# Kernel optimization log

Measured on AMD Instinct MI355X. Metric: run time of the kernel, lower is better.

## Reference

```python
"""Hybrid decoder block with parallel head groups (Hymba-style integration).

Each layer: sandwich-normalised single mixer sub-layer whose mixing width is split
into two head groups fed by ONE combined input projection:
  group A: chunked causal gMLP spatial gating (8 heads x 128 ch, chunks of 128 positions)
  group B: Griffin RG-LRU (width-4 causal depthwise conv + real-gated linear recurrence,
           8 block-diagonal gate blocks of 128 ch)
Each branch is multiplied by its own SiLU gate path (Mamba-block widening), RMS-normalised
per branch (Hymba branch norm / scale), concatenated and sent through ONE output projection.
After the post-norm residual add, a Gemma-3n style per-layer input embedding p[l] is
projected to D_MODEL, gated by sigmoid(W h), and added to the residual.

Inputs:  x (BATCH, SEQ, D_MODEL), p (DEPTH, BATCH, SEQ, 256), per-layer weights stacked on DEPTH.
Output:  (BATCH, SEQ, D_MODEL).
"""
import jax, jax.numpy as jnp
from jax import lax

D_MODEL = 2048
BATCH = 4
SEQ = 8192
DEPTH = 1

D_MIX = D_MODEL
D_GMLP = D_MIX // 2
D_LRU = D_MIX - D_GMLP
CHUNK = 128
GMLP_HEAD_DIM = 128
N_GMLP_HEADS = D_GMLP // GMLP_HEAD_DIM
LRU_BLOCK = 128
N_LRU_BLOCKS = D_LRU // LRU_BLOCK
CONV_WIDTH = 4
LRU_C = 8.0
D_PLE = 256
EPS = 1e-6
D_IN_PROJ = 3 * D_GMLP + 2 * D_LRU


def rmsnorm(x, g):
    xf = x.astype(jnp.float32)
    y = xf * lax.rsqrt(jnp.mean(xf * xf, axis=-1, keepdims=True) + EPS)
    return (y * g.astype(jnp.float32)).astype(x.dtype)


def layernorm(x, g, b):
    xf = x.astype(jnp.float32)
    mu = jnp.mean(xf, axis=-1, keepdims=True)
    xc = xf - mu
    y = xc * lax.rsqrt(jnp.mean(xc * xc, axis=-1, keepdims=True) + EPS)
    return (y * g.astype(jnp.float32) + b.astype(jnp.float32)).astype(x.dtype)


def gmlp_branch(u, v, ln_g, ln_b, w_s, b_s):
    bsz, s, _ = v.shape
    u = jax.nn.gelu(u)
    v = layernorm(jax.nn.gelu(v), ln_g, ln_b)
    vc = v.reshape(bsz, s // CHUNK, CHUNK, N_GMLP_HEADS, GMLP_HEAD_DIM)
    causal = jnp.tril(jnp.ones((CHUNK, CHUNK), dtype=bool))
    w = jnp.where(causal[None], w_s, jnp.zeros_like(w_s))
    mixed = jnp.einsum('hts,bcshd->bcthd', w, vc) + jnp.transpose(b_s)[None, None, :, :, None]
    return u * mixed.reshape(bsz, s, D_GMLP)


def _lin_rec_combine(left, right):
    a_l, b_l = left
    a_r, b_r = right
    return a_l * a_r, a_r * b_l + b_r


def rglru_branch(xb, conv_w, conv_b, w_a, b_a, w_x, b_x, lam):
    bsz, s, c = xb.shape
    xc = lax.conv_general_dilated(
        xb, conv_w, window_strides=(1,), padding=[(CONV_WIDTH - 1, 0)],
        dimension_numbers=('NWC', 'WIO', 'NWC'), feature_group_count=c) + conv_b
    xh = xc.reshape(bsz, s, N_LRU_BLOCKS, LRU_BLOCK)
    r = jax.nn.sigmoid(jnp.einsum('bshi,hij->bshj', xh, w_a) + b_a).reshape(bsz, s, c)
    i = jax.nn.sigmoid(jnp.einsum('bshi,hij->bshj', xh, w_x) + b_x).reshape(bsz, s, c)
    log_a = -LRU_C * r.astype(jnp.float32) * jax.nn.softplus(-lam.astype(jnp.float32))
    a = jnp.exp(log_a)
    mult = jnp.sqrt(-jnp.expm1(2.0 * log_a))
    is_first = (jnp.arange(s) == 0)[None, :, None]
    mult = jnp.where(is_first, jnp.ones_like(mult), mult)
    bt = mult * (i * xc).astype(jnp.float32)
    _, h = lax.associative_scan(_lin_rec_combine, (a, bt), axis=1)
    return h.astype(xb.dtype)


def setup_inputs(seed: int = 0) -> dict:
    key = jax.random.key(seed)
    ks = jax.random.split(key, 24)
    f32 = jnp.float32
    n = lambda k, shape, scale: jax.random.normal(k, shape, f32) * scale
    gain = lambda k, shape: 1.0 + 0.01 * jax.random.normal(k, shape, f32)
    x = jax.random.normal(ks[0], (BATCH, SEQ, D_MODEL), f32)
    p = jax.random.normal(ks[1], (DEPTH, BATCH, SEQ, D_PLE), f32)
    pre_g = gain(ks[2], (DEPTH, D_MODEL))
    w_in = n(ks[3], (DEPTH, D_MODEL, D_IN_PROJ), D_MODEL ** -0.5)
    gmlp_ln_g = gain(ks[4], (DEPTH, D_GMLP))
    gmlp_ln_b = n(ks[5], (DEPTH, D_GMLP), 0.01)
    gmlp_ws = n(ks[6], (DEPTH, N_GMLP_HEADS, CHUNK, CHUNK), CHUNK ** -0.5)
    gmlp_bs = gain(ks[7], (DEPTH, N_GMLP_HEADS, CHUNK))
    conv_w = n(ks[8], (DEPTH, CONV_WIDTH, 1, D_LRU), CONV_WIDTH ** -0.5)
    conv_b = n(ks[9], (DEPTH, D_LRU), 0.01)
    w_a = n(ks[10], (DEPTH, N_LRU_BLOCKS, LRU_BLOCK, LRU_BLOCK), LRU_BLOCK ** -0.5)
    b_a = n(ks[11], (DEPTH, N_LRU_BLOCKS, LRU_BLOCK), 0.01)
    w_x = n(ks[12], (DEPTH, N_LRU_BLOCKS, LRU_BLOCK, LRU_BLOCK), LRU_BLOCK ** -0.5)
    b_x = n(ks[13], (DEPTH, N_LRU_BLOCKS, LRU_BLOCK), 0.01)
    a0 = jax.random.uniform(ks[14], (DEPTH, D_LRU), f32, 0.9, 0.999)
    s0 = a0 ** (1.0 / LRU_C)
    lam = jnp.log(s0) - jnp.log1p(-s0)
    gmlp_out_g = gain(ks[15], (DEPTH, D_GMLP))
    lru_out_g = gain(ks[16], (DEPTH, D_LRU))
    w_out = n(ks[17], (DEPTH, D_MIX, D_MODEL), D_MIX ** -0.5)
    post_g = gain(ks[18], (DEPTH, D_MODEL))
    w_pe = n(ks[19], (DEPTH, D_PLE, D_MODEL), D_PLE ** -0.5)
    w_pg = n(ks[20], (DEPTH, D_MODEL, D_MODEL), D_MODEL ** -0.5)
    return {"x": x, "p": p, "pre_g": pre_g, "w_in": w_in, "gmlp_ln_g": gmlp_ln_g,
            "gmlp_ln_b": gmlp_ln_b, "gmlp_ws": gmlp_ws, "gmlp_bs": gmlp_bs,
            "conv_w": conv_w, "conv_b": conv_b, "w_a": w_a, "b_a": b_a, "w_x": w_x,
            "b_x": b_x, "lam": lam, "gmlp_out_g": gmlp_out_g, "lru_out_g": lru_out_g,
            "w_out": w_out, "post_g": post_g, "w_pe": w_pe, "w_pg": w_pg}


def reference(x, p, pre_g, w_in, gmlp_ln_g, gmlp_ln_b, gmlp_ws, gmlp_bs, conv_w, conv_b,
              w_a, b_a, w_x, b_x, lam, gmlp_out_g, lru_out_g, w_out, post_g, w_pe, w_pg):
    h = x
    splits = [D_GMLP, 2 * D_GMLP, 3 * D_GMLP, 3 * D_GMLP + D_LRU]
    for l in range(DEPTH):
        hn = rmsnorm(h, pre_g[l])
        z = hn @ w_in[l]
        u, v, gate_a, xb, gate_b = jnp.split(z, splits, axis=-1)
        ya = gmlp_branch(u, v, gmlp_ln_g[l], gmlp_ln_b[l], gmlp_ws[l], gmlp_bs[l]) * jax.nn.silu(gate_a)
        yb = rglru_branch(xb, conv_w[l], conv_b[l], w_a[l], b_a[l], w_x[l], b_x[l], lam[l]) * jax.nn.silu(gate_b)
        y = jnp.concatenate([rmsnorm(ya, gmlp_out_g[l]), rmsnorm(yb, lru_out_g[l])], axis=-1)
        h = h + rmsnorm(y @ w_out[l], post_g[l])
        h = h + (p[l] @ w_pe[l]) * jax.nn.sigmoid(h @ w_pg[l])
    return h
```

## Files before the change

### kernel.hip

```cpp
#define MK_N_LAUNCHES 1
#include <hip/hip_runtime.h>
#include <hip/hip_cooperative_groups.h>
#include <cstdio>
#include <cstdint>
namespace cg = cooperative_groups;
namespace pg8 {
#define PG8_LAS __attribute__((address_space(3)))
typedef unsigned short bf16_t;
typedef short bf16x8 __attribute__((ext_vector_type(8)));
typedef float f32x4 __attribute__((ext_vector_type(4)));
typedef unsigned u32x4 __attribute__((ext_vector_type(4)));
constexpr int BM = 256, BK = 64, HALF = 128, HTB = HALF * BK * 2  , STAGE_BYTES = 8 * HTB, NXCD = 8, WGM = 8;

__host__ __device__ __forceinline__ int lds_byte(int r, int c) { const int st = (r >> 4) * 2 + (c >> 5), rr = r & 15, cc = c & 31, ob = rr * 64 + cc * 2; return st * 1024 + (ob ^ (((ob >> 9) & 1) << 5)); }
__host__ __device__ __forceinline__ void stage_rc(int b, int& R, int& C) { const int st = b / 1024, sb = b % 1024, swz = sb ^ (((sb >> 9) & 1) << 5); R = (st >> 1) * 16 + swz / 64; C = (st & 1) * 32 + (swz % 64) / 2; }
__host__ __device__ __forceinline__ int perm32(int rho) { const int n = rho >> 4, i = rho & 15; return 8 * (i >> 2) + 4 * n + (i & 3); }

struct Unit { int pm, pn; };
struct Gemm { const bf16_t* A; const bf16_t* Bt; int M, N, K; };

struct StaticOrder {
    int nM, nN, nwg, G, c;
    __host__ __device__ void init(int M, int N, int G_, int c_) { nM = M / BM; nN = N / BM; nwg = nM * nN; G = G_; c = c_; }
    __host__ __device__ bool next(int i, Unit& u) const {
        const long L = (long)i * G + c; if (L >= nwg) return false;
        int wgid = (int)L; { const int q = nwg / NXCD, r = nwg % NXCD, xcd = wgid % NXCD, off = wgid / NXCD; wgid = (xcd < r ? xcd * (q + 1) : r * (q + 1) + (xcd - r) * q) + off; }
        const int nig = WGM * nN, gid = wgid / nig, fm = gid * WGM, gsz = (nM - fm) < WGM ? (nM - fm) : WGM;
        u.pm = fm + ((wgid % nig) % gsz); u.pn = (wgid % nig) / gsz; return true;
    }
    __device__ __forceinline__ void a_ready(const Unit&) const {}
    __device__ __forceinline__ void done(const Unit&) const {}
};

__device__ __forceinline__ unsigned cvt_pk_bf16(float lo, float hi) { unsigned r; asm volatile("v_cvt_pk_bf16_f32 %0, %1, %2" : "=v"(r) : "v"(lo), "v"(hi)); return r; }
typedef float f32x2 __attribute__((ext_vector_type(2)));
typedef unsigned u32x2 __attribute__((ext_vector_type(2)));
__device__ __forceinline__ float fast_sigmoid(float x) { return __builtin_amdgcn_rcpf(1.0f + __expf(-x)); }

struct EpiPlain {
    static constexpr bool PERM = true, AFTER_DRAIN = false;
    bf16_t* O; int ldc;
    __device__ __forceinline__ void operator()(const f32x4 (&acc)[2][2][4][2], const Unit& u, int wr, int wc, int fr, int fq) const {
        const int row0 = u.pm * BM + wr * 64 + fr, col0 = u.pn * BM + wc * 32 + 8 * fq;
#pragma unroll
        for (int ai = 0; ai < 2; ++ai)
#pragma unroll
            for (int m = 0; m < 4; ++m) { bf16_t* rowp = O + (size_t)(row0 + ai * HALF + m * 16) * ldc + col0;
#pragma unroll
                for (int bj = 0; bj < 2; ++bj) { const f32x4 v0 = acc[ai][bj][m][0], v1 = acc[ai][bj][m][1];
                    u32x4 w; w.x = cvt_pk_bf16(v0[0], v0[1]); w.y = cvt_pk_bf16(v0[2], v0[3]); w.z = cvt_pk_bf16(v1[0], v1[1]); w.w = cvt_pk_bf16(v1[2], v1[3]);
                    *(u32x4*)(rowp + bj * HALF) = w; } }
    }
};

struct EpiZ {
    static constexpr bool PERM = true, AFTER_DRAIN = false;
    bf16_t* Z; int ldc; f32x2* vst;
    __device__ __forceinline__ void operator()(const f32x4 (&acc)[2][2][4][2], const Unit& u, int wr, int wc, int fr, int fq) const {
        const int row0 = u.pm * BM + wr * 64 + fr, col0 = u.pn * BM + wc * 32 + 8 * fq;
        const int grp = u.pn >> 2;
#pragma unroll
        for (int ai = 0; ai < 2; ++ai)
#pragma unroll
            for (int m = 0; m < 4; ++m) { const int row = row0 + ai * HALF + m * 16; bf16_t* rowp = Z + (size_t)row * ldc + col0;
                float s = 0.f, q = 0.f;
#pragma unroll
                for (int bj = 0; bj < 2; ++bj) { f32x4 v[2] = {acc[ai][bj][m][0], acc[ai][bj][m][1]};
                    if (grp != 3) {
#pragma unroll
                        for (int n = 0; n < 2; ++n)
#pragma unroll
                            for (int j = 0; j < 4; ++j) { const float x = v[n][j]; const float a = (grp < 2) ? 1.5957691216f * (x + 0.044715f * x * x * x) : x; v[n][j] = x * fast_sigmoid(a); }
                    }
                    if (grp == 1) {
#pragma unroll
                        for (int n = 0; n < 2; ++n)
#pragma unroll
                            for (int j = 0; j < 4; ++j) { s += v[n][j]; q += v[n][j] * v[n][j]; }
                    }
                    u32x4 w; w.x = cvt_pk_bf16(v[0][0], v[0][1]); w.y = cvt_pk_bf16(v[0][2], v[0][3]); w.z = cvt_pk_bf16(v[1][0], v[1][1]); w.w = cvt_pk_bf16(v[1][2], v[1][3]);
                    *(u32x4*)(rowp + bj * HALF) = w; }
                if (grp == 1) { s += __shfl_xor(s, 16); s += __shfl_xor(s, 32); q += __shfl_xor(q, 16); q += __shfl_xor(q, 32);
                    if (fq == 0) vst[(size_t)row * 16 + (u.pn - 4) * 4 + wc] = (f32x2){s, q}; }
            }
    }
};

struct EpiO {
    static constexpr bool PERM = true, AFTER_DRAIN = false;
    bf16_t* O; int ldc; float* sso;
    __device__ __forceinline__ void operator()(const f32x4 (&acc)[2][2][4][2], const Unit& u, int wr, int wc, int fr, int fq) const {
        const int row0 = u.pm * BM + wr * 64 + fr, col0 = u.pn * BM + wc * 32 + 8 * fq;
#pragma unroll
        for (int ai = 0; ai < 2; ++ai)
#pragma unroll
            for (int m = 0; m < 4; ++m) { const int row = row0 + ai * HALF + m * 16; bf16_t* rowp = O + (size_t)row * ldc + col0;
                float q = 0.f;
#pragma unroll
                for (int bj = 0; bj < 2; ++bj) { const f32x4 v0 = acc[ai][bj][m][0], v1 = acc[ai][bj][m][1];
#pragma unroll
                    for (int j = 0; j < 4; ++j) { q += v0[j] * v0[j]; q += v1[j] * v1[j]; }
                    u32x4 w; w.x = cvt_pk_bf16(v0[0], v0[1]); w.y = cvt_pk_bf16(v0[2], v0[3]); w.z = cvt_pk_bf16(v1[0], v1[1]); w.w = cvt_pk_bf16(v1[2], v1[3]);
                    *(u32x4*)(rowp + bj * HALF) = w; }
                q += __shfl_xor(q, 16); q += __shfl_xor(q, 32);
                if (fq == 0) sso[(size_t)row * 32 + u.pn * 4 + wc] = q;
            }
    }
};

struct EpiOut {
    static constexpr bool PERM = false, AFTER_DRAIN = false;
    float* out; const bf16_t* pe; int ldc;
    __device__ __forceinline__ void operator()(const f32x4 (&acc)[2][2][4][2], const Unit& u, int wr, int wc, int fr, int fq) const {
        const int row0 = u.pm * BM + wr * 64 + fr, col0 = u.pn * BM + wc * 32 + 4 * fq;
#pragma unroll
        for (int ai = 0; ai < 2; ++ai)
#pragma unroll
            for (int m = 0; m < 4; ++m) { const size_t off = (size_t)(row0 + ai * HALF + m * 16) * ldc + col0;
#pragma unroll
                for (int bj = 0; bj < 2; ++bj)
#pragma unroll
                    for (int n = 0; n < 2; ++n) { const size_t o2 = off + bj * HALF + n * 16;
                        const f32x4 h1 = *(const f32x4*)(out + o2); const u32x2 pw = *(const u32x2*)(pe + o2); const f32x4 a = acc[ai][bj][m][n];
                        f32x4 r;
                        r[0] = h1[0] + __uint_as_float(pw.x << 16) * fast_sigmoid(a[0]);
                        r[1] = h1[1] + __uint_as_float(pw.x & 0xffff0000u) * fast_sigmoid(a[1]);
                        r[2] = h1[2] + __uint_as_float(pw.y << 16) * fast_sigmoid(a[2]);
                        r[3] = h1[3] + __uint_as_float(pw.y & 0xffff0000u) * fast_sigmoid(a[3]);
                        *(f32x4*)(out + o2) = r; }
                asm volatile("" ::: "memory"); }
    }
};

template <class Epi, class Sched, bool ALIGN_EPI = false, bool SP2 = false>
__device__ __forceinline__ void gemm_phase(PG8_LAS unsigned char* lds, const Gemm g, const Sched& S, const Epi& E, int tid_in) {
    int tid_ = tid_in; asm volatile("" : "+v"(tid_));
    const int tid = tid_, wid = __builtin_amdgcn_readfirstlane(tid >> 6), lane = tid & 63, wr = wid >> 2, wc = wid & 3, fr = lane & 15, fq = lane >> 4;
    const int K = g.K, nt = K / BK;
    unsigned voffA[2], voffB[2];
#pragma unroll
    for (int i = 0; i < 2; ++i) { int R, C; stage_rc(tid * 16 + i * 8192, R, C); const int Rb = Epi::PERM ? ((R & ~31) + perm32(R & 31)) : R;
        voffA[i] = (unsigned)(R * K + C) * 2u; voffB[i] = (unsigned)(Rb * K + C) * 2u; }
    const size_t kstep = (size_t)(BK * 2);
    const size_t hstep = (size_t)HALF * K * 2;
    const size_t tstep = 2 * hstep;
    const unsigned ldsw = (unsigned)wid * 1024u;
    const int aoff = lds_byte(wr * 64 + fr, fq * 8), boff = lds_byte(wc * 32 + fr, fq * 8);
#define PG8_SA(b, h) (((b) * 2 + (h)) * HTB)
#define PG8_SB(b, h) ((4 + (b) * 2 + (h)) * HTB)
#define PG8_STAGE(bufoff, gbase, voff) do { _Pragma("unroll") for (int _i = 0; _i < 2; ++_i) \
        __builtin_amdgcn_global_load_lds((const unsigned*)((const char*)(gbase) + (voff)[_i]), (PG8_LAS unsigned*)(lds + (bufoff) + ldsw + _i * 8192), 16, 0, 0); } while (0)
// ... 21 lines not shown
    S.a_ready(cur);
    if constexpr (SP2) {
        PG8_STAGE(PG8_SB(0, 0), cB, voffB); PG8_STAGE(PG8_SB(0, 1), cB + hstep, voffB); PG8_STAGE(PG8_SA(0, 0), cA, voffA); PG8_STAGE(PG8_SA(0, 1), cA + hstep, voffA);
        if (wr == 1) PG8_BAR;
        PG8_WAIT_V(2); PG8_BAR;
        PG8_STAGE(PG8_SB(1, 0), cB + kstep, voffB); PG8_STAGE(PG8_SA(1, 0), cA + kstep, voffA); PG8_STAGE(PG8_SB(1, 1), cB + hstep + kstep, voffB);
        PG8_WAIT_V(6); PG8_BAR;
    } else {
        PG8_STAGE(PG8_SB(0, 0), cB, voffB); PG8_STAGE(PG8_SA(0, 0), cA, voffA); PG8_STAGE(PG8_SB(0, 1), cB + hstep, voffB); PG8_STAGE(PG8_SA(0, 1), cA + hstep, voffA);
        if (wr == 1) PG8_BAR;
        PG8_WAIT_V(4); PG8_BAR;
        PG8_STAGE(PG8_SB(1, 0), cB + kstep, voffB); PG8_STAGE(PG8_SA(1, 0), cA + kstep, voffA); PG8_STAGE(PG8_SB(1, 1), cB + hstep + kstep, voffB);
        PG8_WAIT_V(6); PG8_BAR;
    }
    for (;;) {
        const bool has_next = S.next(ui + 1, nxt);
        const char* nA = has_next ? (const char*)g.A + (size_t)nxt.pm * tstep : cA; const char* nB = has_next ? (const char*)g.Bt + (size_t)nxt.pn * tstep : cB;
        for (int t = 0; t < nt; t += 2) {
            const bool last = (t == nt - 2);
            const char* a1 = cA + (size_t)(t + 1) * kstep;
            const char* a2 = last ? nA : cA + (size_t)(t + 2) * kstep; const char* b2 = last ? nB : cB + (size_t)(t + 2) * kstep;
            const char* a3 = a2 + kstep; const char* b3 = b2 + kstep;
            if (last && has_next) S.a_ready(nxt);
            if constexpr (SP2) {
            PG8_LDB(B0, 0, 0); PG8_LDB(B1, 0, 1); PG8_SCHED; PG8_LDA(At, 0, 0); PG8_STAGE(PG8_SA(1, 1), a1 + hstep, voffA);
            PG8_WAIT_V(8); PG8_WAIT_L(0); PG8_BAR; PG8_MMA(0, 0, At, B0); PG8_MMA(0, 1, At, B1); PG8_BAR; PG8_SCHED;
            PG8_LDA(At, 0, 1); PG8_STAGE(PG8_SB(0, 0), b2, voffB); PG8_STAGE(PG8_SB(0, 1), b2 + hstep, voffB); PG8_STAGE(PG8_SA(0, 0), a2, voffA);
            PG8_WAIT_V(8); PG8_WAIT_L(0); PG8_BAR; PG8_MMA(1, 0, At, B0); PG8_MMA(1, 1, At, B1); PG8_BAR; PG8_SCHED;
            PG8_LDB(B0, 1, 0); PG8_LDB(B1, 1, 1); PG8_SCHED; PG8_LDA(At, 1, 0); PG8_STAGE(PG8_SA(0, 1), a2 + hstep, voffA);
            PG8_WAIT_V(8); PG8_WAIT_L(0); PG8_BAR; PG8_MMA(0, 0, At, B0); PG8_MMA(0, 1, At, B1); PG8_BAR; PG8_SCHED;
            PG8_LDA(At, 1, 1); PG8_STAGE(PG8_SB(1, 0), b3, voffB); PG8_STAGE(PG8_SB(1, 1), b3 + hstep, voffB); PG8_STAGE(PG8_SA(1, 0), a3, voffA);
            PG8_WAIT_V(8); PG8_WAIT_L(0); PG8_BAR; PG8_MMA(1, 0, At, B0); PG8_MMA(1, 1, At, B1); PG8_BAR; PG8_SCHED;
            } else {
            PG8_LDB(B0, 0, 0); PG8_SCHED; PG8_LDA(At, 0, 0); PG8_STAGE(PG8_SA(1, 1), a1 + hstep, voffA);
            PG8_WAIT_L(8); PG8_BAR; PG8_WAIT_L(0); PG8_MMA(0, 0, At, B0); PG8_BAR; PG8_SCHED;
            PG8_LDB(B1, 0, 1); PG8_STAGE(PG8_SB(0, 0), b2, voffB);
            PG8_BAR; PG8_WAIT_L(0); PG8_MMA(0, 1, At, B1); PG8_BAR;
            PG8_LDA(At, 0, 1); PG8_STAGE(PG8_SA(0, 0), a2, voffA);
            PG8_BAR; PG8_WAIT_L(0); PG8_MMA(1, 0, At, B0); PG8_BAR; PG8_SCHED;
            PG8_STAGE(PG8_SB(0, 1), b2 + hstep, voffB);
            PG8_WAIT_V(6); PG8_BAR; PG8_MMA(1, 1, At, B1); PG8_BAR;
            PG8_LDB(B0, 1, 0); PG8_SCHED; PG8_LDA(At, 1, 0); PG8_STAGE(PG8_SA(0, 1), a2 + hstep, voffA);
            PG8_WAIT_L(8); PG8_BAR; PG8_WAIT_L(0); PG8_MMA(0, 0, At, B0); PG8_BAR; PG8_SCHED;
            PG8_LDB(B1, 1, 1); PG8_STAGE(PG8_SB(1, 0), b3, voffB);
            PG8_BAR; PG8_WAIT_L(0); PG8_MMA(0, 1, At, B1); PG8_BAR;
            PG8_LDA(At, 1, 1); PG8_STAGE(PG8_SA(1, 0), a3, voffA);
// ... 20 lines not shown
    if constexpr (!ALIGN_EPI) { if (wr == 0) PG8_BAR; }
    PG8_BAR;
    if constexpr (Epi::AFTER_DRAIN) { E.fused(acc, cur, wr, wc, fr, fq, lds, wid, lane); S.done(cur); }
#undef PG8_SA
#undef PG8_SB
#undef PG8_STAGE
#undef PG8_LDA
#undef PG8_LDB
#undef PG8_MMA
#undef PG8_WAIT_V
#undef PG8_WAIT_L
#undef PG8_BAR
#undef PG8_SCHED
}
}

constexpr int BATCH = 4, SEQ = 8192, DM = 2048, M = BATCH * SEQ, DG = 1024, DL = 1024, NZ = 5120, DP = 256, CHK = 128, NH = 8;
constexpr float EPS = 1e-6f;
constexpr int NWAVES = 8, NTHR = NWAVES * 64;
#ifndef MK_N_LAUNCHES
#define MK_N_LAUNCHES 1
#endif
constexpr int N_PHASES = 8;

constexpr size_t MiB = 1u << 20;
constexpr size_t WS_WIN = 2 * MiB;
constexpr size_t WS_WOUT = 22 * MiB;
constexpr size_t WS_WPG = 30 * MiB;
constexpr size_t WS_WPE = 38 * MiB;
constexpr size_t WS_WA = 39 * MiB;
constexpr size_t WS_WX = WS_WA + 256 * 1024;
constexpr size_t WS_WSM = WS_WX + 256 * 1024;
constexpr size_t WS_VST = 40 * MiB;
constexpr size_t WS_SSA = 44 * MiB;
constexpr size_t WS_SSB = 45 * MiB;
constexpr size_t WS_SSO = 46 * MiB;
constexpr size_t WS_AGG = 50 * MiB;
constexpr size_t WS_A1 = 64 * MiB;
constexpr size_t WS_PBF = 192 * MiB;
constexpr size_t WS_PE = 208 * MiB;
constexpr size_t WS_Z = 336 * MiB;
constexpr size_t WS_Y = 656 * MiB;
constexpr size_t WS_O = 784 * MiB;
constexpr size_t WS_END = 912 * MiB;

constexpr int LDS_BYTES = 147456;
constexpr int IMG0 = 0, IMG1 = 32768, IMG2 = 65536, IMG3 = 98304, MISC = 131072;
constexpr int MISC_STAT = MISC, MISC_PART = MISC + 1024, MISC_CPART = MISC + 5120;

#define LAS __attribute__((address_space(3)))
typedef unsigned short bf16;
typedef unsigned char uchar;
typedef float f32x4 __attribute__((ext_vector_type(4)));
typedef float f32x2 __attribute__((ext_vector_type(2)));
typedef unsigned u32x4 __attribute__((ext_vector_type(4)));
typedef unsigned u32x2 __attribute__((ext_vector_type(2)));
typedef short bf16x8 __attribute__((ext_vector_type(8)));

__device__ __forceinline__ unsigned f2bf(float f) { unsigned u = __builtin_bit_cast(unsigned, f); return (u + 0x7fffu + ((u >> 16) & 1u)) >> 16; }
__device__ __forceinline__ unsigned pk2(float lo, float hi) { return f2bf(lo) | (f2bf(hi) << 16); }
__device__ __forceinline__ float bflo(unsigned w) { return __uint_as_float(w << 16); }
__device__ __forceinline__ float bfhi(unsigned w) { return __uint_as_float(w & 0xffff0000u); }
__device__ __forceinline__ float wave_sum(float v) {
#pragma unroll
    for (int o = 1; o < 64; o <<= 1) v += __shfl_xor(v, o);
    return v;
}
__device__ __forceinline__ float sigmoidf_(float x) { return __builtin_amdgcn_rcpf(1.0f + __expf(-x)); }

struct Args { const float* in[21]; float* out; unsigned char* ws; int ph_lo, ph_hi; };
typedef const __attribute__((address_space(4))) Args* ArgP;
struct Frame {
    LAS uchar* lds;
    int tid, lane, wave, G, bid;
    int wv;
    ArgP ap;
};
#define PHASE_BEGIN(F) do { int w_ = (F).wv; unsigned z_ = 0u; ArgP a_ = (ArgP)__builtin_amdgcn_kernarg_segment_ptr(); asm volatile("" : "+s"(w_), "+s"(a_), "+s"(z_)); \
    const int l_ = (int)__builtin_amdgcn_mbcnt_hi(~0u, __builtin_amdgcn_mbcnt_lo(~0u, z_));     \
    (F).lane = l_; (F).wave = w_; (F).tid = w_ * 64 + l_; (F).ap = a_; } while (0)

__device__ __forceinline__ void p0_transpose_item(const float* W, int K, int N, bf16* WT, LAS float* scr, int item, int lane, const float* ks0, const float* ks1, int ksplit) {
    const int nblk = N / 32, kb = item / nblk, nb = item % nblk, k0 = 64 * kb, n0 = 32 * nb;
// ... 161 lines not shown
            if (APPLY) *(LAS u32x4*)(F.lds + IMG3 + img_off(4 * tg4 + j, cg)) = gg[j]; }
    }
    __syncthreads();
    f32x4 accA[8], accX[8];
#pragma unroll
    for (int T = 0; T < 8; ++T) { accA[T] = (f32x4){0.f, 0.f, 0.f, 0.f}; accX[T] = (f32x4){0.f, 0.f, 0.f, 0.f}; }
    {
        bf16x8 afa[4], afx[4];
#pragma unroll
        for (int kk = 0; kk < 4; ++kk) { afa[kk] = *(const LAS bf16x8*)(F.lds + IMG1 + img_off(16 * w + fr, 4 * kk + fq)); afx[kk] = *(const LAS bf16x8*)(F.lds + IMG2 + img_off(16 * w + fr, 4 * kk + fq)); }
#pragma unroll
        for (int T = 0; T < 8; ++T)
#pragma unroll
            for (int kk = 0; kk < 4; ++kk) { const bf16x8 bfr = *(const LAS bf16x8*)(F.lds + IMG0 + img_off(16 * T + fr, 4 * kk + fq));
                accA[T] = __builtin_amdgcn_mfma_f32_16x16x32_bf16(afa[kk], bfr, accA[T], 0, 0, 0);
                accX[T] = __builtin_amdgcn_mfma_f32_16x16x32_bf16(afx[kk], bfr, accX[T], 0, 0, 0); }
    }
    const int chl = 16 * w + 4 * fq;
    float ba[4], bx[4], sp[4], H[4], Ap[4];
    { const f32x4 a = *(const f32x4*)(F.ap->in[11] + 128 * h + chl), b = *(const f32x4*)(F.ap->in[13] + 128 * h + chl), lm = *(const f32x4*)(F.ap->in[14] + 128 * h + chl);
      ba[0] = a.x; ba[1] = a.y; ba[2] = a.z; ba[3] = a.w; bx[0] = b.x; bx[1] = b.y; bx[2] = b.z; bx[3] = b.w;
      const float lmv[4] = {lm.x, lm.y, lm.z, lm.w};
#pragma unroll
      for (int r = 0; r < 4; ++r) { const float xx = -lmv[r]; sp[r] = (xx > 0.f ? xx : 0.f) + log1pf(__expf(-fabsf(xx))); } }
#pragma unroll
    for (int r = 0; r < 4; ++r) { H[r] = 0.f; Ap[r] = 1.f; }
    if (APPLY) {
#pragma unroll
        for (int r = 0; r < 4; ++r) { float hh = 0.f;
#pragma unroll
            for (int p = 0; p < 4; ++p) { const f32x2 ab = cpart[p * 128 + chl + r]; hh = ab.x * hh + ab.y; }
            H[r] = hh; } }
#pragma unroll
    for (int T = 0; T < 8; ++T) { const int t = 16 * T + fr; const bool first = (tseq0 + t) == 0;
        const int o = img_off(t, 2 * w + (fq >> 1)) + (fq & 1) * 8;
        const u32x2 xw = *(const LAS u32x2*)(F.lds + IMG0 + o);
        const float xcv[4] = {bflo(xw.x), bfhi(xw.x), bflo(xw.y), bfhi(xw.y)};
        float gvv[4] = {0.f, 0.f, 0.f, 0.f};
        if (APPLY) { const u32x2 gw = *(const LAS u32x2*)(F.lds + IMG3 + o); gvv[0] = bflo(gw.x); gvv[1] = bfhi(gw.x); gvv[2] = bflo(gw.y); gvv[3] = bfhi(gw.y); }
        float yv[4];
#pragma unroll
        for (int r = 0; r < 4; ++r) {
            const float rg = sigmoidf_(accA[T][r] + ba[r]), ig = sigmoidf_(accX[T][r] + bx[r]);
            const float la = -8.0f * rg * sp[r]; const float a = __expf(la); const float x2 = 2.0f * la;
            const float m2 = (x2 > -0.25f) ? -x2 * (1.0f + x2 * 0.5f * (1.0f + x2 * (1.0f / 3.0f) * (1.0f + x2 * 0.25f * (1.0f + x2 * 0.2f * (1.0f + x2 * (1.0f / 6.0f)))))) : 1.0f - __expf(x2);
            const float mult = first ? 1.0f : sqrtf(m2);
            float A = a, B = mult * (ig * xcv[r]);
            { float Aq, Bq;
              Aq = DPP_F(1.0f, A, 0x111); Bq = DPP_F(0.0f, B, 0x111); B = A * Bq + B; A = A * Aq;
              Aq = DPP_F(1.0f, A, 0x112); Bq = DPP_F(0.0f, B, 0x112); B = A * Bq + B; A = A * Aq;
              Aq = DPP_F(1.0f, A, 0x114); Bq = DPP_F(0.0f, B, 0x114); B = A * Bq + B; A = A * Aq;
              Aq = DPP_F(1.0f, A, 0x118); Bq = DPP_F(0.0f, B, 0x118); B = A * Bq + B; A = A * Aq; }
            const float At = DPP_F(0.0f, A, 0x15F), Bt = DPP_F(0.0f, B, 0x15F);
            const float hv = A * H[r] + B;
            H[r] = At * H[r] + Bt; Ap[r] = Ap[r] * At;
            yv[r] = hv * gvv[r];
        }
        if (APPLY) {
            float q = (yv[0] * yv[0] + yv[1] * yv[1]) + (yv[2] * yv[2] + yv[3] * yv[3]);
            u32x2 ow; ow.x = pk2(yv[0], yv[1]); ow.y = pk2(yv[2], yv[3]);
            *(u32x2*)(Y + (size_t)(t0 + t) * DM + DG + 128 * h + chl) = ow;
            q += __shfl_xor(q, 16); q += __shfl_xor(q, 32);
            if (fq == 0) part[w * 128 + t] = q;
        }
    }
    if (!APPLY) { if (fr == 0) {
#pragma unroll
        for (int r = 0; r < 4; ++r) AGG[(size_t)c * DL + 128 * h + chl + r] = (f32x2){Ap[r], H[r]}; } }
    __syncthreads();
// ... 59 lines not shown
    __syncthreads();
}

__global__ void __launch_bounds__(NTHR, 2) mk_fwd(Args args_unused) {
    extern __shared__ __attribute__((aligned(16))) unsigned char lds_raw[];
    Frame F;
    F.lds = (LAS uchar*)lds_raw; F.G = gridDim.x; F.bid = blockIdx.x; F.wv = __builtin_amdgcn_readfirstlane((int)threadIdx.x >> 6);
    PHASE_BEGIN(F);
    const int lo = F.ap->ph_lo, hi = F.ap->ph_hi;
#define IN(k) (lo <= (k) && (k) < hi)
#if MK_N_LAUNCHES == 1
#define SEAM(k) do { if (IN(k) && IN((k) + 1)) { PHASE_BEGIN(F); xcd_barrier((unsigned*)F.ap->ws, (volatile LAS unsigned*)(F.lds + LDS_BARST), F.tid); } } while (0)
#else
#define SEAM(k) do { } while (0)
#endif
#define WSB(off) ((bf16*)((uchar*)F.ap->ws + (off)))
#define WSF(off) ((float*)((uchar*)F.ap->ws + (off)))

    if (F.tid < 2) ((volatile LAS unsigned*)(F.lds + LDS_BARST))[F.tid] = 0u;
    if (IN(0)) {
#if MK_N_LAUNCHES == 1
        if (F.bid == 0) { unsigned* bw = (unsigned*)F.ap->ws; for (int i = F.tid; i < 4096; i += NTHR) __hip_atomic_store(bw + i, 0u, __ATOMIC_RELAXED, __HIP_MEMORY_SCOPE_AGENT); }
#endif
        p0_prologue(F); __syncthreads(); }
#if MK_N_LAUNCHES == 1
    cg::this_grid().sync();
    PHASE_BEGIN(F);
    if (F.tid == 0) (void)xb_add((unsigned*)F.ap->ws + XB_XCNT(xb_xcc_id()), 1u);
#endif
    if (IN(1)) {
        PHASE_BEGIN(F);
        { pg8::Gemm g{WSB(WS_A1), WSB(WS_WIN), M, NZ, DM}; pg8::StaticOrder S; S.init(M, NZ, F.G, F.bid);
          pg8::EpiZ E{WSB(WS_Z), NZ, (pg8::f32x2*)WSF(WS_VST)};
          pg8::gemm_phase<pg8::EpiZ, pg8::StaticOrder, true, true>(F.lds, g, S, E, F.tid); }
        PHASE_BEGIN(F);
        { pg8::Gemm g{WSB(WS_PBF), WSB(WS_WPE), M, DM, DP}; pg8::StaticOrder S; S.init(M, DM, F.G, F.bid);
          pg8::EpiPlain E{WSB(WS_PE), DM};
          pg8::gemm_phase<pg8::EpiPlain, pg8::StaticOrder, true, true>(F.lds, g, S, E, F.tid); }
    }
    SEAM(1);
    if (IN(2)) {
        PHASE_BEGIN(F);
        int cur = -1;
        for (int u = F.bid; u < 2048; u += F.G) { const int h = u & 7, c = u >> 3;
            if (h != cur) { __syncthreads(); load_img(F.lds + IMG1, WSB(WS_WSM) + (size_t)h * 16384, F.tid); cur = h; }
            gmlp_unit(F, c, h); }
        PHASE_BEGIN(F);
        cur = -1;
        for (int u = F.bid; u < 2048; u += F.G) { const int h = u & 7, c = u >> 3;
            if (h != cur) { __syncthreads(); load_img(F.lds + IMG1, WSB(WS_WA) + (size_t)h * 16384, F.tid); load_img(F.lds + IMG2, WSB(WS_WX) + (size_t)h * 16384, F.tid); cur = h; }
            lru_unit<false>(F, c, h); }
        __syncthreads();
    }
    SEAM(2);
    if (IN(3)) {
        PHASE_BEGIN(F);
        int cur = -1;
        for (int u = F.bid; u < 2048; u += F.G) { const int h = u & 7, c = u >> 3;
            if (h != cur) { __syncthreads(); load_img(F.lds + IMG1, WSB(WS_WA) + (size_t)h * 16384, F.tid); load_img(F.lds + IMG2, WSB(WS_WX) + (size_t)h * 16384, F.tid); cur = h; }
            lru_unit<true>(F, c, h); }
        __syncthreads();
    }
    SEAM(3);
    if (IN(4)) {
        PHASE_BEGIN(F);
        const float* SSA = WSF(WS_SSA); const float* SSB = WSF(WS_SSB); bf16* Yb = WSB(WS_Y);
        const int gw = F.bid * NWAVES + F.wave, NGW = F.G * NWAVES;
        for (int m = gw; m < M; m += NGW) {
            const f32x4 a0 = *(const f32x4*)(SSA + (size_t)m * 8), a1 = *(const f32x4*)(SSA + (size_t)m * 8 + 4), b0 = *(const f32x4*)(SSB + (size_t)m * 8), b1 = *(const f32x4*)(SSB + (size_t)m * 8 + 4);
            const float ra = 1.0f / sqrtf(((a0.x + a0.y) + (a0.z + a0.w) + (a1.x + a1.y) + (a1.z + a1.w)) * (1.0f / DG) + EPS);
            const float rb = 1.0f / sqrtf(((b0.x + b0.y) + (b0.z + b0.w) + (b1.x + b1.y) + (b1.z + b1.w)) * (1.0f / DL) + EPS);
            u32x4* yr = (u32x4*)(Yb + (size_t)m * DM) + F.lane;
#pragma unroll
            for (int j = 0; j < 4; ++j) { const float sc = j < 2 ? ra : rb; u32x4 v = yr[64 * j];
                v.x = pk2(bflo(v.x) * sc, bfhi(v.x) * sc); v.y = pk2(bflo(v.y) * sc, bfhi(v.y) * sc); v.z = pk2(bflo(v.z) * sc, bfhi(v.z) * sc); v.w = pk2(bflo(v.w) * sc, bfhi(v.w) * sc);
                yr[64 * j] = v; }
        }
    }
    SEAM(4);
    if (IN(5)) {
        PHASE_BEGIN(F);
        pg8::Gemm g{WSB(WS_Y), WSB(WS_WOUT), M, DM, DM}; pg8::StaticOrder S; S.init(M, DM, F.G, F.bid);
        pg8::EpiO E{WSB(WS_O), DM, WSF(WS_SSO)};
        pg8::gemm_phase<pg8::EpiO, pg8::StaticOrder, true, true>(F.lds, g, S, E, F.tid);
    }
    SEAM(5);
    if (IN(6)) {
        PHASE_BEGIN(F);
        const float* SSO = WSF(WS_SSO); const float* x = F.ap->in[0]; const float* pg = F.ap->in[18]; const bf16* Ob = WSB(WS_O); bf16* H1 = WSB(WS_A1); float* outp = (float*)F.ap->out;
        const int gw = F.bid * NWAVES + F.wave, NGW = F.G * NWAVES;
        for (int m = gw; m < M; m += NGW) {
            float s = (F.lane < 32) ? SSO[(size_t)m * 32 + F.lane] : 0.f; s = wave_sum(s);
            const float rstd = 1.0f / sqrtf(s * (1.0f / DM) + EPS);
            const f32x4* xr = (const f32x4*)(x + (size_t)m * DM) + F.lane; const u32x2* orow = (const u32x2*)(Ob + (size_t)m * DM) + F.lane;
            f32x4* outr = (f32x4*)(outp + (size_t)m * DM) + F.lane; u32x2* hr = (u32x2*)(H1 + (size_t)m * DM) + F.lane;
#pragma unroll
            for (int j = 0; j < 8; ++j) { const f32x4 xv = xr[64 * j]; const u32x2 ov = orow[64 * j]; const f32x4 g = ((const f32x4*)pg)[F.lane + 64 * j];
                f32x4 hv; hv.x = xv.x + bflo(ov.x) * rstd * g.x; hv.y = xv.y + bfhi(ov.x) * rstd * g.y; hv.z = xv.z + bflo(ov.y) * rstd * g.z; hv.w = xv.w + bfhi(ov.y) * rstd * g.w;
                outr[64 * j] = hv; u32x2 hb; hb.x = pk2(hv.x, hv.y); hb.y = pk2(hv.z, hv.w); hr[64 * j] = hb; }
        }
    }
    SEAM(6);
    if (IN(7)) {
        PHASE_BEGIN(F);
        pg8::Gemm g{WSB(WS_A1), WSB(WS_WPG), M, DM, DM}; pg8::StaticOrder S; S.init(M, DM, F.G, F.bid);
        pg8::EpiOut E{(float*)F.ap->out, WSB(WS_PE), DM};
        pg8::gemm_phase<pg8::EpiOut, pg8::StaticOrder, true, true>(F.lds, g, S, E, F.tid);
    }
#undef IN
#undef SEAM
}

extern "C" void kernel_launch(void* const* d_in, const int* in_sizes, int n_in, void* d_out, int out_size, void* d_ws, size_t ws_size, hipStream_t stream) {
    static int grid = 0;
    if (grid == 0) {
        if (n_in != 21 || in_sizes[0] != M * DM || out_size != M * DM || ws_size < WS_END) { fprintf(stderr, "kernel_launch: unexpected problem (n_in %d, in0 %d, out %d, ws %zu); nothing launched\n", n_in, n_in > 0 ? in_sizes[0] : -1, out_size, ws_size); grid = -1; return; }
        int dev = 0, cus = 0, per_cu = 0;
        if (hipGetDevice(&dev) != hipSuccess || hipDeviceGetAttribute(&cus, hipDeviceAttributeMultiprocessorCount, dev) != hipSuccess) { fprintf(stderr, "kernel_launch: device query failed\n"); grid = -1; return; }
        if (hipFuncSetAttribute((const void*)mk_fwd, hipFuncAttributeMaxDynamicSharedMemorySize, LDS_BYTES) != hipSuccess) { fprintf(stderr, "kernel_launch: hipFuncSetAttribute failed\n"); grid = -1; return; }
        if (hipOccupancyMaxActiveBlocksPerMultiprocessor(&per_cu, (const void*)mk_fwd, NTHR, LDS_BYTES) != hipSuccess || per_cu < 1) { fprintf(stderr, "kernel_launch: occupancy query says %d blocks per CU\n", per_cu); per_cu = 1; }
        (void)hipGetLastError();
        grid = cus;
    }
    if (grid < 0) return;
    Args a{};
    for (int i = 0; i < 21; ++i) a.in[i] = (const float*)d_in[i];
    a.out = (float*)d_out; a.ws = (unsigned char*)d_ws;
#if MK_N_LAUNCHES == 1
    a.ph_lo = 0; a.ph_hi = N_PHASES;
// ... 10 lines not shown
```

Baseline: 1.865 ms.

## Fold branch RMS-norm scaling into out-projection GEMM and defer residual write

Removes the separate phase that rescaled Y per branch. Per-row scale factors now sit in LDS, and the EpiO GEMM applies them to the accumulator: ra/rb at the K midpoint and rb in the epilogue. Phase 6 no longer writes the fp32 h1 to the output. It stores only the bf16 H1 and a per-row rstd, and the final EpiOut epilogue rebuilds h1 from x, O, rstd and post_g. The LRU recurrence also moves to exp2/rcp/sqrt intrinsics with constants folded in, pk2 uses the hardware bf16 convert, and a PROBE_DOUBLE repetition macro is added, off by default. The midpoint rescale assumes the gMLP/LRU column split falls exactly at half of K, and the final epilogue now reads more data.

Result: faster. 1.800 ms (-3.5%).

```diff
diff --git a/kernel.hip b/kernel.hip
--- a/kernel.hip
+++ b/kernel.hip
@@ -1,4 +1,5 @@
 #define MK_N_LAUNCHES 1
+#define PROBE_DOUBLE 0
 #include <hip/hip_runtime.h>
 #include <hip/hip_cooperative_groups.h>
 #include <cstdio>
@@ -38,7 +39,7 @@
 __device__ __forceinline__ float fast_sigmoid(float x) { return __builtin_amdgcn_rcpf(1.0f + __expf(-x)); }
 
 struct EpiPlain {
-    static constexpr bool PERM = true, AFTER_DRAIN = false;
+    static constexpr bool PERM = true, AFTER_DRAIN = false, MIDSCALE = false;
     bf16_t* O; int ldc;
     __device__ __forceinline__ void operator()(const f32x4 (&acc)[2][2][4][2], const Unit& u, int wr, int wc, int fr, int fq) const {
         const int row0 = u.pm * BM + wr * 64 + fr, col0 = u.pn * BM + wc * 32 + 8 * fq;
@@ -54,7 +55,7 @@
 };
 
 struct EpiZ {
-    static constexpr bool PERM = true, AFTER_DRAIN = false;
+    static constexpr bool PERM = true, AFTER_DRAIN = false, MIDSCALE = false;
     bf16_t* Z; int ldc; f32x2* vst;
     __device__ __forceinline__ void operator()(const f32x4 (&acc)[2][2][4][2], const Unit& u, int wr, int wc, int fr, int fq) const {
         const int row0 = u.pm * BM + wr * 64 + fr, col0 = u.pn * BM + wc * 32 + 8 * fq;
@@ -87,17 +88,28 @@
 };
 
 struct EpiO {
-    static constexpr bool PERM = true, AFTER_DRAIN = false;
-    bf16_t* O; int ldc; float* sso;
+    static constexpr bool PERM = true, AFTER_DRAIN = false, MIDSCALE = true;
+    bf16_t* O; int ldc; float* sso; const PG8_LAS f32x2* rr; mutable int ui;
+    __device__ __forceinline__ void midscale(f32x4 (&acc)[2][2][4][2], int wr, int fr) const {
+#pragma unroll
+        for (int ai = 0; ai < 2; ++ai)
+#pragma unroll
+            for (int m = 0; m < 4; ++m) { const float s = rr[ui * 256 + ai * HALF + wr * 64 + m * 16 + fr].x;
+#pragma unroll
+                for (int bj = 0; bj < 2; ++bj)
+#pragma unroll
+                    for (int n = 0; n < 2; ++n) acc[ai][bj][m][n] *= s; }
+    }
     __device__ __forceinline__ void operator()(const f32x4 (&acc)[2][2][4][2], const Unit& u, int wr, int wc, int fr, int fq) const {
         const int row0 = u.pm * BM + wr * 64 + fr, col0 = u.pn * BM + wc * 32 + 8 * fq;
 #pragma unroll
         for (int ai = 0; ai < 2; ++ai)
 #pragma unroll
             for (int m = 0; m < 4; ++m) { const int row = row0 + ai * HALF + m * 16; bf16_t* rowp = O + (size_t)row * ldc + col0;
+                const float s = rr[ui * 256 + ai * HALF + wr * 64 + m * 16 + fr].y;
                 float q = 0.f;
 #pragma unroll
-                for (int bj = 0; bj < 2; ++bj) { const f32x4 v0 = acc[ai][bj][m][0], v1 = acc[ai][bj][m][1];
+                for (int bj = 0; bj < 2; ++bj) { const f32x4 v0 = acc[ai][bj][m][0] * s, v1 = acc[ai][bj][m][1] * s;
 #pragma unroll
                     for (int j = 0; j < 4; ++j) { q += v0[j] * v0[j]; q += v1[j] * v1[j]; }
                     u32x4 w; w.x = cvt_pk_bf16(v0[0], v0[1]); w.y = cvt_pk_bf16(v0[2], v0[3]); w.z = cvt_pk_bf16(v1[0], v1[1]); w.w = cvt_pk_bf16(v1[2], v1[3]);
@@ -105,28 +117,30 @@
                 q += __shfl_xor(q, 16); q += __shfl_xor(q, 32);
                 if (fq == 0) sso[(size_t)row * 32 + u.pn * 4 + wc] = q;
             }
+        ++ui;
     }
 };
 
 struct EpiOut {
-    static constexpr bool PERM = false, AFTER_DRAIN = false;
-    float* out; const bf16_t* pe; int ldc;
+    static constexpr bool PERM = false, AFTER_DRAIN = false, MIDSCALE = false;
+    float* out; const float* x; const bf16_t* o; const bf16_t* pe; const float* rstd; const float* pg; int ldc;
     __device__ __forceinline__ void operator()(const f32x4 (&acc)[2][2][4][2], const Unit& u, int wr, int wc, int fr, int fq) const {
         const int row0 = u.pm * BM + wr * 64 + fr, col0 = u.pn * BM + wc * 32 + 4 * fq;
 #pragma unroll
         for (int ai = 0; ai < 2; ++ai)
 #pragma unroll
-            for (int m = 0; m < 4; ++m) { const size_t off = (size_t)(row0 + ai * HALF + m * 16) * ldc + col0;
+            for (int m = 0; m < 4; ++m) { const int row = row0 + ai * HALF + m * 16; const size_t off = (size_t)row * ldc + col0; const float rs = rstd[row];
 #pragma unroll
                 for (int bj = 0; bj < 2; ++bj)
 #pragma unroll
                     for (int n = 0; n < 2; ++n) { const size_t o2 = off + bj * HALF + n * 16;
-                        const f32x4 h1 = *(const f32x4*)(out + o2); const u32x2 pw = *(const u32x2*)(pe + o2); const f32x4 a = acc[ai][bj][m][n];
+                        const f32x4 xv = *(const f32x4*)(x + o2); const u32x2 ow = *(const u32x2*)(o + o2); const u32x2 pw = *(const u32x2*)(pe + o2);
+                        const f32x4 gv = *(const f32x4*)(pg + col0 + bj * HALF + n * 16); const f32x4 a = acc[ai][bj][m][n];
                         f32x4 r;
-                        r[0] = h1[0] + __uint_as_float(pw.x << 16) * fast_sigmoid(a[0]);
-                        r[1] = h1[1] + __uint_as_float(pw.x & 0xffff0000u) * fast_sigmoid(a[1]);
-                        r[2] = h1[2] + __uint_as_float(pw.y << 16) * fast_sigmoid(a[2]);
-                        r[3] = h1[3] + __uint_as_float(pw.y & 0xffff0000u) * fast_sigmoid(a[3]);
+                        r[0] = xv[0] + __uint_as_float(ow.x << 16) * rs * gv[0] + __uint_as_float(pw.x << 16) * fast_sigmoid(a[0]);
+                        r[1] = xv[1] + __uint_as_float(ow.x & 0xffff0000u) * rs * gv[1] + __uint_as_float(pw.x & 0xffff0000u) * fast_sigmoid(a[1]);
+                        r[2] = xv[2] + __uint_as_float(ow.y << 16) * rs * gv[2] + __uint_as_float(pw.y << 16) * fast_sigmoid(a[2]);
+                        r[3] = xv[3] + __uint_as_float(ow.y & 0xffff0000u) * rs * gv[3] + __uint_as_float(pw.y & 0xffff0000u) * fast_sigmoid(a[3]);
                         *(f32x4*)(out + o2) = r; }
                 asm volatile("" ::: "memory"); }
     }
@@ -194,6 +208,7 @@
             const char* a2 = last ? nA : cA + (size_t)(t + 2) * kstep; const char* b2 = last ? nB : cB + (size_t)(t + 2) * kstep;
             const char* a3 = a2 + kstep; const char* b3 = b2 + kstep;
             if (last && has_next) S.a_ready(nxt);
+            if constexpr (Epi::MIDSCALE) { if (t == nt / 2) E.midscale(acc, wr, fr); }
             if constexpr (SP2) {
             PG8_LDB(B0, 0, 0); PG8_LDB(B1, 0, 1); PG8_SCHED; PG8_LDA(At, 0, 0); PG8_STAGE(PG8_SA(1, 1), a1 + hstep, voffA);
             PG8_WAIT_V(8); PG8_WAIT_L(0); PG8_BAR; PG8_MMA(0, 0, At, B0); PG8_MMA(0, 1, At, B1); PG8_BAR; PG8_SCHED;
@@ -260,6 +275,10 @@
 #define MK_N_LAUNCHES 1
 #endif
 constexpr int N_PHASES = 8;
+#ifndef PROBE_DOUBLE
+#define PROBE_DOUBLE 0
+#endif
+#define REPS(k) for (int rep_ = 0; rep_ < 1 + ((PROBE_DOUBLE >> (k)) & 1); ++rep_)
 
 constexpr size_t MiB = 1u << 20;
 constexpr size_t WS_WIN = 2 * MiB;
@@ -274,6 +293,7 @@
 constexpr size_t WS_SSB = 45 * MiB;
 constexpr size_t WS_SSO = 46 * MiB;
 constexpr size_t WS_AGG = 50 * MiB;
+constexpr size_t WS_RSTD = 52 * MiB;
 constexpr size_t WS_A1 = 64 * MiB;
 constexpr size_t WS_PBF = 192 * MiB;
 constexpr size_t WS_PE = 208 * MiB;
@@ -296,7 +316,7 @@
 typedef short bf16x8 __attribute__((ext_vector_type(8)));
 
 __device__ __forceinline__ unsigned f2bf(float f) { unsigned u = __builtin_bit_cast(unsigned, f); return (u + 0x7fffu + ((u >> 16) & 1u)) >> 16; }
-__device__ __forceinline__ unsigned pk2(float lo, float hi) { return f2bf(lo) | (f2bf(hi) << 16); }
+__device__ __forceinline__ unsigned pk2(float lo, float hi) { unsigned r; asm("v_cvt_pk_bf16_f32 %0, %1, %2" : "=v"(r) : "v"(lo), "v"(hi)); return r; }
 __device__ __forceinline__ float bflo(unsigned w) { return __uint_as_float(w << 16); }
 __device__ __forceinline__ float bfhi(unsigned w) { return __uint_as_float(w & 0xffff0000u); }
 __device__ __forceinline__ float wave_sum(float v) {
@@ -504,7 +524,8 @@
       ba[0] = a.x; ba[1] = a.y; ba[2] = a.z; ba[3] = a.w; bx[0] = b.x; bx[1] = b.y; bx[2] = b.z; bx[3] = b.w;
       const float lmv[4] = {lm.x, lm.y, lm.z, lm.w};
 #pragma unroll
-      for (int r = 0; r < 4; ++r) { const float xx = -lmv[r]; sp[r] = (xx > 0.f ? xx : 0.f) + log1pf(__expf(-fabsf(xx))); } }
+      for (int r = 0; r < 4; ++r) { const float xx = -lmv[r]; const float spl = (xx > 0.f ? xx : 0.f) + log1pf(__expf(-fabsf(xx)));
+          sp[r] = -8.0f * 1.44269504f * spl; ba[r] *= -1.44269504f; bx[r] *= -1.44269504f; } }
 #pragma unroll
     for (int r = 0; r < 4; ++r) { H[r] = 0.f; Ap[r] = 1.f; }
     if (APPLY) {
@@ -523,10 +544,11 @@
         float yv[4];
 #pragma unroll
         for (int r = 0; r < 4; ++r) {
-            const float rg = sigmoidf_(accA[T][r] + ba[r]), ig = sigmoidf_(accX[T][r] + bx[r]);
-            const float la = -8.0f * rg * sp[r]; const float a = __expf(la); const float x2 = 2.0f * la;
-            const float m2 = (x2 > -0.25f) ? -x2 * (1.0f + x2 * 0.5f * (1.0f + x2 * (1.0f / 3.0f) * (1.0f + x2 * 0.25f * (1.0f + x2 * 0.2f * (1.0f + x2 * (1.0f / 6.0f)))))) : 1.0f - __expf(x2);
-            const float mult = first ? 1.0f : sqrtf(m2);
+            const float rg = __builtin_amdgcn_rcpf(1.0f + __builtin_amdgcn_exp2f(__builtin_fmaf(accA[T][r], -1.44269504f, ba[r])));
+            const float ig = __builtin_amdgcn_rcpf(1.0f + __builtin_amdgcn_exp2f(__builtin_fmaf(accX[T][r], -1.44269504f, bx[r])));
+            const float a = __builtin_amdgcn_exp2f(sp[r] * rg);
+            const float m2 = __builtin_fmaf(-a, a, 1.0f);
+            const float mult = first ? 1.0f : __builtin_amdgcn_sqrtf(m2);
             float A = a, B = mult * (ig * xcv[r]);
             { float Aq, Bq;
               Aq = DPP_F(1.0f, A, 0x111); Bq = DPP_F(0.0f, B, 0x111); B = A * Bq + B; A = A * Aq;
@@ -632,13 +654,13 @@
 #if MK_N_LAUNCHES == 1
         if (F.bid == 0) { unsigned* bw = (unsigned*)F.ap->ws; for (int i = F.tid; i < 4096; i += NTHR) __hip_atomic_store(bw + i, 0u, __ATOMIC_RELAXED, __HIP_MEMORY_SCOPE_AGENT); }
 #endif
-        p0_prologue(F); __syncthreads(); }
+        REPS(0) { p0_prologue(F); __syncthreads(); } }
 #if MK_N_LAUNCHES == 1
     cg::this_grid().sync();
     PHASE_BEGIN(F);
     if (F.tid == 0) (void)xb_add((unsigned*)F.ap->ws + XB_XCNT(xb_xcc_id()), 1u);
 #endif
-    if (IN(1)) {
+    if (IN(1)) REPS(1) {
         PHASE_BEGIN(F);
         { pg8::Gemm g{WSB(WS_A1), WSB(WS_WIN), M, NZ, DM}; pg8::StaticOrder S; S.init(M, NZ, F.G, F.bid);
           pg8::EpiZ E{WSB(WS_Z), NZ, (pg8::f32x2*)WSF(WS_VST)};
@@ -649,7 +671,7 @@
           pg8::gemm_phase<pg8::EpiPlain, pg8::StaticOrder, true, true>(F.lds, g, S, E, F.tid); }
     }
     SEAM(1);
-    if (IN(2)) {
+    if (IN(2)) REPS(2) {
         PHASE_BEGIN(F);
         int cur = -1;
         for (int u = F.bid; u < 2048; u += F.G) { const int h = u & 7, c = u >> 3;
@@ -663,7 +685,7 @@
         __syncthreads();
     }
     SEAM(2);
-    if (IN(3)) {
+    if (IN(3)) REPS(3) {
         PHASE_BEGIN(F);
         int cur = -1;
         for (int u = F.bid; u < 2048; u += F.G) { const int h = u & 7, c = u >> 3;
@@ -672,49 +694,45 @@
         __syncthreads();
     }
     SEAM(3);
-    if (IN(4)) {
+    if (IN(5)) REPS(5) {
         PHASE_BEGIN(F);
-        const float* SSA = WSF(WS_SSA); const float* SSB = WSF(WS_SSB); bf16* Yb = WSB(WS_Y);
-        const int gw = F.bid * NWAVES + F.wave, NGW = F.G * NWAVES;
-        for (int m = gw; m < M; m += NGW) {
-            const f32x4 a0 = *(const f32x4*)(SSA + (size_t)m * 8), a1 = *(const f32x4*)(SSA + (size_t)m * 8 + 4), b0 = *(const f32x4*)(SSB + (size_t)m * 8), b1 = *(const f32x4*)(SSB + (size_t)m * 8 + 4);
-            const float ra = 1.0f / sqrtf(((a0.x + a0.y) + (a0.z + a0.w) + (a1.x + a1.y) + (a1.z + a1.w)) * (1.0f / DG) + EPS);
-            const float rb = 1.0f / sqrtf(((b0.x + b0.y) + (b0.z + b0.w) + (b1.x + b1.y) + (b1.z + b1.w)) * (1.0f / DL) + EPS);
-            u32x4* yr = (u32x4*)(Yb + (size_t)m * DM) + F.lane;
-#pragma unroll
-            for (int j = 0; j < 4; ++j) { const float sc = j < 2 ? ra : rb; u32x4 v = yr[64 * j];
-                v.x = pk2(bflo(v.x) * sc, bfhi(v.x) * sc); v.y = pk2(bflo(v.y) * sc, bfhi(v.y) * sc); v.z = pk2(bflo(v.z) * sc, bfhi(v.z) * sc); v.w = pk2(bflo(v.w) * sc, bfhi(v.w) * sc);
-                yr[64 * j] = v; }
+        pg8::StaticOrder S; S.init(M, DM, F.G, F.bid);
+        {
+            const float* SSA = WSF(WS_SSA); const float* SSB = WSF(WS_SSB); LAS f32x2* rr = (LAS f32x2*)(F.lds + MISC);
+            for (int i = 0; i < 4; ++i) { pg8::Unit u; if (!S.next(i, u)) break;
+                if (F.tid < 256) { const size_t row = (size_t)u.pm * 256 + F.tid;
+                    const f32x4 a0 = *(const f32x4*)(SSA + row * 8), a1 = *(const f32x4*)(SSA + row * 8 + 4), b0 = *(const f32x4*)(SSB + row * 8), b1 = *(const f32x4*)(SSB + row * 8 + 4);
+                    const float ra = 1.0f / sqrtf(((a0.x + a0.y) + (a0.z + a0.w) + (a1.x + a1.y) + (a1.z + a1.w)) * (1.0f / DG) + EPS);
+                    const float rb = 1.0f / sqrtf(((b0.x + b0.y) + (b0.z + b0.w) + (b1.x + b1.y) + (b1.z + b1.w)) * (1.0f / DL) + EPS);
+                    rr[i * 256 + F.tid] = (f32x2){ra / rb, rb}; } }
+            __syncthreads();
         }
-    }
-    SEAM(4);
-    if (IN(5)) {
+        pg8::Gemm g{WSB(WS_Y), WSB(WS_WOUT), M, DM, DM};
+        pg8::EpiO E{WSB(WS_O), DM, WSF(WS_SSO), (const LAS pg8::f32x2*)(F.lds + MISC), 0};
+        pg8::gemm_phase<pg8::EpiO, pg8::StaticOrder, true, true>(F.lds, g, S, E, F.tid);
+        __syncthreads();
+    }
+    SEAM(5);
+    if (IN(6)) REPS(6) {
         PHASE_BEGIN(F);
-        pg8::Gemm g{WSB(WS_Y), WSB(WS_WOUT), M, DM, DM}; pg8::StaticOrder S; S.init(M, DM, F.G, F.bid);
-        pg8::EpiO E{WSB(WS_O), DM, WSF(WS_SSO)};
-        pg8::gemm_phase<pg8::EpiO, pg8::StaticOrder, true, true>(F.lds, g, S, E, F.tid);
-    }
-    SEAM(5);
-    if (IN(6)) {
-        PHASE_BEGIN(F);
-        const float* SSO = WSF(WS_SSO); const float* x = F.ap->in[0]; const float* pg = F.ap->in[18]; const bf16* Ob = WSB(WS_O); bf16* H1 = WSB(WS_A1); float* outp = (float*)F.ap->out;
+        const float* SSO = WSF(WS_SSO); const float* x = F.ap->in[0]; const float* pg = F.ap->in[18]; const bf16* Ob = WSB(WS_O); bf16* H1 = WSB(WS_A1); float* RS = WSF(WS_RSTD);
         const int gw = F.bid * NWAVES + F.wave, NGW = F.G * NWAVES;
         for (int m = gw; m < M; m += NGW) {
             float s = (F.lane < 32) ? SSO[(size_t)m * 32 + F.lane] : 0.f; s = wave_sum(s);
             const float rstd = 1.0f / sqrtf(s * (1.0f / DM) + EPS);
+            if (F.lane == 0) RS[m] = rstd;
             const f32x4* xr = (const f32x4*)(x + (size_t)m * DM) + F.lane; const u32x2* orow = (const u32x2*)(Ob + (size_t)m * DM) + F.lane;
-            f32x4* outr = (f32x4*)(outp + (size_t)m * DM) + F.lane; u32x2* hr = (u32x2*)(H1 + (size_t)m * DM) + F.lane;
+            u32x2* hr = (u32x2*)(H1 + (size_t)m * DM) + F.lane;
 #pragma unroll
             for (int j = 0; j < 8; ++j) { const f32x4 xv = xr[64 * j]; const u32x2 ov = orow[64 * j]; const f32x4 g = ((const f32x4*)pg)[F.lane + 64 * j];
-                f32x4 hv; hv.x = xv.x + bflo(ov.x) * rstd * g.x; hv.y = xv.y + bfhi(ov.x) * rstd * g.y; hv.z = xv.z + bflo(ov.y) * rstd * g.z; hv.w = xv.w + bfhi(ov.y) * rstd * g.w;
-                outr[64 * j] = hv; u32x2 hb; hb.x = pk2(hv.x, hv.y); hb.y = pk2(hv.z, hv.w); hr[64 * j] = hb; }
+                u32x2 hb; hb.x = pk2(xv.x + bflo(ov.x) * rstd * g.x, xv.y + bfhi(ov.x) * rstd * g.y); hb.y = pk2(xv.z + bflo(ov.y) * rstd * g.z, xv.w + bfhi(ov.y) * rstd * g.w); hr[64 * j] = hb; }
         }
     }
     SEAM(6);
     if (IN(7)) {
         PHASE_BEGIN(F);
         pg8::Gemm g{WSB(WS_A1), WSB(WS_WPG), M, DM, DM}; pg8::StaticOrder S; S.init(M, DM, F.G, F.bid);
-        pg8::EpiOut E{(float*)F.ap->out, WSB(WS_PE), DM};
+        pg8::EpiOut E{(float*)F.ap->out, F.ap->in[0], WSB(WS_O), WSB(WS_PE), WSF(WS_RSTD), F.ap->in[18], DM};
         pg8::gemm_phase<pg8::EpiOut, pg8::StaticOrder, true, true>(F.lds, g, S, E, F.tid);
     }
 #undef IN
```
